# Optimization experiments

Hardware: AMD Instinct MI355X
Metric: run time of the kernel (lower is better)

## Reference

```python
"""Two-layer hybrid decoder trunk: parallel gated branches (Griffin-style merge) of a
causal multi-scale pooling mixer (PoolFormer-style) and causal stick-breaking attention,
each branch widened with a SiLU gate path (Mamba-block style), pre-RMSNorm, residual adds,
final RMSNorm.

Inputs:
  x           (BATCH, SEQ, D_MODEL)               residual stream
  norm_g      (DEPTH, D_MODEL)                    pre-mixer RMSNorm gains
  w_in        (DEPTH, D_MODEL, IN_WIDTH)          single combined input projection
  b_gate      (DEPTH, 2 * D_MODEL)                biases of the two per-channel branch gates
  pool_w      (DEPTH, N_POOL_GROUPS, POOL_GROUP, POOL_GROUP)  per-group linear maps
  pool_scale  (DEPTH, POOL_WIDTH)                 per-channel scale of the pooling mixer
  w_pool_up   (DEPTH, POOL_WIDTH, D_MODEL)        pooling branch -> D_MODEL
  w_attn_up   (DEPTH, ATTN_WIDTH, D_MODEL)        attention branch -> D_MODEL
  w_out       (DEPTH, D_MODEL, D_MODEL)           output projection after the gated merge
  final_g     (D_MODEL,)                          final RMSNorm gain
Output:
  (BATCH, SEQ, D_MODEL)
"""
import jax, jax.numpy as jnp
from jax import lax
import numpy as np

D_MODEL = 1024
BATCH = 4
SEQ = 8192
DEPTH = 2

POOL_WIDTH = D_MODEL // 2
POOL_WINDOWS = (2, 4, 8, 16)
N_POOL_GROUPS = len(POOL_WINDOWS)
POOL_GROUP = POOL_WIDTH // N_POOL_GROUPS
N_HEADS = 8
HEAD_DIM = 64
ATTN_WIDTH = N_HEADS * HEAD_DIM
Q_BLOCK = 128
IN_WIDTH = 2 * POOL_WIDTH + 4 * ATTN_WIDTH + 2 * D_MODEL
RMS_EPS = 1e-6


def rms_norm(x, g):
    xf = x.astype(jnp.float32)
    y = xf * lax.rsqrt(jnp.mean(xf * xf, axis=-1, keepdims=True) + RMS_EPS)
    return (y * g.astype(jnp.float32)).astype(x.dtype)


def multiscale_pool(u, w_group, scale):
    """u: (B, S, POOL_WIDTH). Group g takes the trailing causal mean over POOL_WINDOWS[g]
    positions (available positions only near the start) minus the token itself, then a
    per-group linear map and a per-channel scale."""
    B, S, _ = u.shape
    grp = u.astype(jnp.float32).reshape(B, S, N_POOL_GROUPS, POOL_GROUP)
    cs = jnp.cumsum(grp, axis=1)
    pos = jnp.arange(S)
    means = []
    for g, w in enumerate(POOL_WINDOWS):
        c = cs[:, :, g]
        prev = jnp.pad(c, ((0, 0), (w, 0), (0, 0)))[:, :S]
        cnt = jnp.minimum(pos + 1, w).astype(jnp.float32)[None, :, None]
        means.append((c - prev) / cnt)
    pooled = jnp.stack(means, axis=2) - grp
    mixed = jnp.einsum('bsgc,gcd->bsgd', pooled, w_group.astype(jnp.float32))
    return (mixed.reshape(B, S, POOL_WIDTH) * scale.astype(jnp.float32)).astype(u.dtype)


def stick_breaking_attention(q, k, v):
    """q, k, v: (B, S, H, Dh). A[t,s] = beta[t,s] * prod_{s<j<t} (1 - beta[t,j]),
    beta = sigmoid(q.k / sqrt(Dh)), strictly causal (s < t), no softmax, no positions.
    Swept over blocks of Q_BLOCK queries."""
    B, S, H, Dh = q.shape
    n_blocks = S // Q_BLOCK
    qb = q.reshape(B, n_blocks, Q_BLOCK, H, Dh).transpose(1, 0, 2, 3, 4)
    kf = k.astype(jnp.float32)
    vf = v.astype(jnp.float32)
    key_pos = jnp.arange(S)
    inv_sqrt_d = 1.0 / float(np.sqrt(Dh))

    def one_block(args):
        q_blk, blk = args
        logits = jnp.einsum('bqhd,bkhd->bhqk', q_blk.astype(jnp.float32), kf) * inv_sqrt_d
        q_pos = blk * Q_BLOCK + jnp.arange(Q_BLOCK)
        mask = (key_pos[None, :] < q_pos[:, None])[None, None]
        log_beta = jax.nn.log_sigmoid(logits)
        log_1m_beta = jnp.where(mask, jax.nn.log_sigmoid(-logits), 0.0)
        later = lax.cumsum(log_1m_beta, axis=3, reverse=True) - log_1m_beta
        wts = jnp.where(mask, jnp.exp(log_beta + later), 0.0)
        return jnp.einsum('bhqk,bkhd->bqhd', wts, vf)

    out = lax.map(one_block, (qb, jnp.arange(n_blocks)))
    return out.transpose(1, 0, 2, 3, 4).reshape(B, S, H, Dh).astype(q.dtype)


def setup_inputs(seed: int = 0) -> dict:
    key = jax.random.key(seed)
    ks = jax.random.split(key, 11)
    f32 = jnp.float32
    x = jax.random.normal(ks[0], (BATCH, SEQ, D_MODEL), f32)
    norm_g = 1.0 + 0.05 * jax.random.normal(ks[1], (DEPTH, D_MODEL), f32)
    w_in = jax.random.normal(ks[2], (DEPTH, D_MODEL, IN_WIDTH), f32) * D_MODEL ** -0.5
    b_gate = 0.01 * jax.random.normal(ks[3], (DEPTH, 2 * D_MODEL), f32)
    pool_w = jax.random.normal(ks[4], (DEPTH, N_POOL_GROUPS, POOL_GROUP, POOL_GROUP), f32) * POOL_GROUP ** -0.5
    pool_scale = 1.0 + 0.1 * jax.random.normal(ks[5], (DEPTH, POOL_WIDTH), f32)
    w_pool_up = jax.random.normal(ks[6], (DEPTH, POOL_WIDTH, D_MODEL), f32) * POOL_WIDTH ** -0.5
    w_attn_up = jax.random.normal(ks[7], (DEPTH, ATTN_WIDTH, D_MODEL), f32) * ATTN_WIDTH ** -0.5
    w_out = jax.random.normal(ks[8], (DEPTH, D_MODEL, D_MODEL), f32) * D_MODEL ** -0.5
    final_g = 1.0 + 0.05 * jax.random.normal(ks[9], (D_MODEL,), f32)
    return {"x": x, "norm_g": norm_g, "w_in": w_in, "b_gate": b_gate, "pool_w": pool_w,
            "pool_scale": pool_scale, "w_pool_up": w_pool_up, "w_attn_up": w_attn_up,
            "w_out": w_out, "final_g": final_g}


def reference(x, norm_g, w_in, b_gate, pool_w, pool_scale, w_pool_up, w_attn_up, w_out, final_g):
    B, S, D = x.shape
    splits = np.cumsum([POOL_WIDTH, POOL_WIDTH, ATTN_WIDTH, ATTN_WIDTH, ATTN_WIDTH, ATTN_WIDTH]).tolist()
    for l in range(DEPTH):
        h = rms_norm(x, norm_g[l])
        proj = jnp.einsum('bsd,de->bse', h, w_in[l])
        u_pool, z_pool, q, k, v, z_attn, gate_logits = jnp.split(proj, splits, axis=-1)
        y_pool = multiscale_pool(u_pool, pool_w[l], pool_scale[l]) * jax.nn.silu(z_pool)
        attn = stick_breaking_attention(q.reshape(B, S, N_HEADS, HEAD_DIM),
                                        k.reshape(B, S, N_HEADS, HEAD_DIM),
                                        v.reshape(B, S, N_HEADS, HEAD_DIM))
        y_attn = attn.reshape(B, S, ATTN_WIDTH) * jax.nn.silu(z_attn)
        gates = jax.nn.sigmoid(gate_logits + b_gate[l]).reshape(B, S, 2, D)
        merged = (gates[:, :, 0] * jnp.einsum('bsp,pd->bsd', y_pool, w_pool_up[l])
                  + gates[:, :, 1] * jnp.einsum('bsa,ad->bsd', y_attn, w_attn_up[l]))
        x = x + jnp.einsum('bsd,de->bse', merged, w_out[l])
    return rms_norm(x, final_g)
```

## Files before the change

### kernel.hip

```cpp
#include <hip/hip_runtime.h>
#include <hip/hip_cooperative_groups.h>
#include <cstdio>
#include <cstdint>
namespace cg = cooperative_groups;
namespace pg8 {
#define PG8_LAS __attribute__((address_space(3)))
typedef unsigned short bf16_t;
typedef short bf16x8 __attribute__((ext_vector_type(8)));
typedef float f32x4 __attribute__((ext_vector_type(4)));
typedef unsigned u32x4 __attribute__((ext_vector_type(4)));
constexpr int BM = 256, BK = 64, HALF = 128, HTB = HALF * BK * 2  , STAGE_BYTES = 8 * HTB, NXCD = 8, WGM = 8;

__host__ __device__ __forceinline__ int lds_byte(int r, int c) { const int st = (r >> 4) * 2 + (c >> 5), rr = r & 15, cc = c & 31, ob = rr * 64 + cc * 2; return st * 1024 + (ob ^ (((ob >> 9) & 1) << 5)); }
__host__ __device__ __forceinline__ void stage_rc(int b, int& R, int& C) { const int st = b / 1024, sb = b % 1024, swz = sb ^ (((sb >> 9) & 1) << 5); R = (st >> 1) * 16 + swz / 64; C = (st & 1) * 32 + (swz % 64) / 2; }
__host__ __device__ __forceinline__ int perm32(int rho) { const int n = rho >> 4, i = rho & 15; return 8 * (i >> 2) + 4 * n + (i & 3); }

struct Unit { int pm, pn; };
struct Gemm { const bf16_t* A; const bf16_t* Bt; int M, N, K, lda, ldb; };

struct StaticOrder {
    int nM, nN, nwg, G, c;
    __host__ __device__ void init(int M, int N, int G_, int c_) { nM = M / BM; nN = N / BM; nwg = nM * nN; G = G_; c = c_; }
    __host__ __device__ bool next(int i, Unit& u) const {
        const long L = (long)i * G + c; if (L >= nwg) return false;
        int wgid = (int)L; { const int q = nwg / NXCD, r = nwg % NXCD, xcd = wgid % NXCD, off = wgid / NXCD; wgid = (xcd < r ? xcd * (q + 1) : r * (q + 1) + (xcd - r) * q) + off; }
        const int nig = WGM * nN, gid = wgid / nig, fm = gid * WGM, gsz = (nM - fm) < WGM ? (nM - fm) : WGM;
        u.pm = fm + ((wgid % nig) % gsz); u.pn = (wgid % nig) / gsz; return true;
    }
    __device__ __forceinline__ void a_ready(const Unit&) const {}
    __device__ __forceinline__ void done(const Unit&) const {}
};

__device__ __forceinline__ unsigned cvt_pk_bf16(float lo, float hi) { unsigned r; asm volatile("v_cvt_pk_bf16_f32 %0, %1, %2" : "=v"(r) : "v"(lo), "v"(hi)); return r; }
typedef float f32x2 __attribute__((ext_vector_type(2)));
__device__ __forceinline__ float bf_lo(unsigned u) { return __uint_as_float(u << 16); }
__device__ __forceinline__ float bf_hi(unsigned u) { return __uint_as_float(u & 0xffff0000u); }
__device__ __forceinline__ float sigmoid_f(float v) { return __builtin_amdgcn_rcpf(1.0f + __builtin_amdgcn_exp2f(-1.4426950408889634f * v)); }
constexpr float RMS_EPS_F = 1e-6f;
constexpr float QSCALE = 0.125f * 1.4426950408889634f;

struct EpiProj {
    static constexpr bool PERM = true, AFTER_DRAIN = false;
    bf16_t *VP, *ZP, *Q, *K, *V, *ZA, *G; const float* ssp; const float* bgate;
    __device__ __forceinline__ void operator()(const f32x4 (&acc)[2][2][4][2], const Unit& u, int wr, int wc, int fr, int fq) const {
        const int pn = u.pn; bf16_t* base; int ld, mode, colt; float sc = 1.f;
        if (pn < 12) { const int seg = pn >> 1; colt = (pn & 1) * 256; ld = 512;
            base = seg == 0 ? VP : seg == 1 ? ZP : seg == 2 ? Q : seg == 3 ? K : seg == 4 ? V : ZA;
            mode = (seg == 1 || seg == 5) ? 1 : 0; if (seg == 2) sc = QSCALE; }
        else { base = G; colt = (pn - 12) * 256; ld = 2048; mode = 2; }
        const int row0 = u.pm * BM + wr * 64 + fr, col0 = colt + wc * 32 + 8 * fq;
        f32x4 bv[2][2];
#pragma unroll
        for (int bj = 0; bj < 2; ++bj)
#pragma unroll
            for (int n = 0; n < 2; ++n) bv[bj][n] = (mode == 2) ? *(const f32x4*)(bgate + col0 + bj * HALF + 4 * n) : (f32x4){0.f, 0.f, 0.f, 0.f};
#pragma unroll
        for (int ai = 0; ai < 2; ++ai)
#pragma unroll
            for (int m = 0; m < 4; ++m) { const int row = row0 + ai * HALF + m * 16;
                const f32x4* sp = (const f32x4*)(ssp + (size_t)row * 16); const f32x4 s0 = sp[0], s1 = sp[1], s2 = sp[2], s3 = sp[3];
                const f32x4 st = (s0 + s1) + (s2 + s3); const float ss = (st[0] + st[1]) + (st[2] + st[3]);
                const float rstd = __builtin_amdgcn_rsqf(ss * (1.0f / 1024.0f) + RMS_EPS_F) * sc;
                bf16_t* rowp = base + (size_t)row * ld + col0;
#pragma unroll
                for (int bj = 0; bj < 2; ++bj) { f32x4 v0 = acc[ai][bj][m][0] * rstd, v1 = acc[ai][bj][m][1] * rstd;
                    if (mode == 2) { v0 = v0 + bv[bj][0]; v1 = v1 + bv[bj][1];
#pragma unroll
                        for (int e = 0; e < 4; ++e) { v0[e] = sigmoid_f(v0[e]); v1[e] = sigmoid_f(v1[e]); } }
                    else if (mode == 1) {
#pragma unroll
                        for (int e = 0; e < 4; ++e) { v0[e] = v0[e] * sigmoid_f(v0[e]); v1[e] = v1[e] * sigmoid_f(v1[e]); } }
                    u32x4 w; w.x = cvt_pk_bf16(v0[0], v0[1]); w.y = cvt_pk_bf16(v0[2], v0[3]); w.z = cvt_pk_bf16(v1[0], v1[1]); w.w = cvt_pk_bf16(v1[2], v1[3]);
                    *(u32x4*)(rowp + bj * HALF) = w; } }
    }
};
template <int PASS> struct EpiMerge {
    static constexpr bool PERM = true, AFTER_DRAIN = false;
    bf16_t* MG; const bf16_t* G;
    __device__ __forceinline__ void operator()(const f32x4 (&acc)[2][2][4][2], const Unit& u, int wr, int wc, int fr, int fq) const {
        const int row0 = u.pm * BM + wr * 64 + fr, col0 = u.pn * BM + wc * 32 + 8 * fq;
#pragma unroll
        for (int ai = 0; ai < 2; ++ai)
#pragma unroll
            for (int m = 0; m < 4; ++m) { const int row = row0 + ai * HALF + m * 16;
#pragma unroll
                for (int bj = 0; bj < 2; ++bj) { const int col = col0 + bj * HALF;
                    const u32x4 gq = *(const u32x4*)(G + (size_t)row * 2048 + PASS * 1024 + col);
                    f32x4 v0 = acc[ai][bj][m][0], v1 = acc[ai][bj][m][1];
                    v0[0] *= bf_lo(gq.x); v0[1] *= bf_hi(gq.x); v0[2] *= bf_lo(gq.y); v0[3] *= bf_hi(gq.y);
                    v1[0] *= bf_lo(gq.z); v1[1] *= bf_hi(gq.z); v1[2] *= bf_lo(gq.w); v1[3] *= bf_hi(gq.w);
                    u32x4* mp = (u32x4*)(MG + (size_t)row * 1024 + col);
                    if (PASS == 1) { const u32x4 pq = *mp;
                        v0[0] += bf_lo(pq.x); v0[1] += bf_hi(pq.x); v0[2] += bf_lo(pq.y); v0[3] += bf_hi(pq.y);
                        v1[0] += bf_lo(pq.z); v1[1] += bf_hi(pq.z); v1[2] += bf_lo(pq.w); v1[3] += bf_hi(pq.w); }
                    u32x4 w; w.x = cvt_pk_bf16(v0[0], v0[1]); w.y = cvt_pk_bf16(v0[2], v0[3]); w.z = cvt_pk_bf16(v1[0], v1[1]); w.w = cvt_pk_bf16(v1[2], v1[3]);
                    *mp = w; } }
    }
};
struct EpiOut {
    static constexpr bool PERM = false, AFTER_DRAIN = false;
    const float* xin; float* xout; bf16_t* XG; const float* gnext; float* ssp; int write_xg;
    __device__ __forceinline__ void operator()(const f32x4 (&acc)[2][2][4][2], const Unit& u, int wr, int wc, int fr, int fq) const {
        typedef unsigned u32x2v __attribute__((ext_vector_type(2)));
        const int col0 = u.pn * BM + wc * 32 + 4 * fq;
#pragma unroll
        for (int ai = 0; ai < 2; ++ai)
#pragma unroll
            for (int m = 0; m < 4; ++m) { const int row = u.pm * BM + ai * HALF + wr * 64 + m * 16 + fr; const size_t off = (size_t)row * 1024 + col0; float ss = 0.f;
#pragma unroll
                for (int bj = 0; bj < 2; ++bj)
#pragma unroll
                    for (int n = 0; n < 2; ++n) { const int co = bj * HALF + n * 16;
                        const f32x4 v = *(const f32x4*)(xin + off + co) + acc[ai][bj][m][n];
                        *(f32x4*)(xout + off + co) = v; ss += (v[0] * v[0] + v[1] * v[1]) + (v[2] * v[2] + v[3] * v[3]);
                        if (write_xg) { const f32x4 gg = *(const f32x4*)(gnext + col0 + co); u32x2v w; w.x = cvt_pk_bf16(v[0] * gg[0], v[1] * gg[1]); w.y = cvt_pk_bf16(v[2] * gg[2], v[3] * gg[3]);
                            *(u32x2v*)(XG + off + co) = w; } }
                ss += __shfl_xor(ss, 16); ss += __shfl_xor(ss, 32);
                if (fq == 0) ssp[(size_t)row * 16 + u.pn * 4 + wc] = ss; }
    }
};
template <class Epi, class Sched, bool ALIGN_EPI = false, bool SP2 = false>
__device__ __forceinline__ void gemm_phase(PG8_LAS unsigned char* lds, const Gemm g_in, const Sched& S, const Epi& E) {
    Gemm g = g_in; asm volatile("" : "+s"(g.A), "+s"(g.Bt));
    int tid_ = threadIdx.x; asm volatile("" : "+v"(tid_));
    const int tid = tid_, wid = __builtin_amdgcn_readfirstlane(tid >> 6), lane = tid & 63, wr = wid >> 2, wc = wid & 3, fr = lane & 15, fq = lane >> 4;
    const int K = g.K, nt = K / BK;
    unsigned voffA[2], voffB[2];
#pragma unroll
    for (int i = 0; i < 2; ++i) { int R, C; stage_rc(tid * 16 + i * 8192, R, C); const int Rb = Epi::PERM ? ((R & ~31) + perm32(R & 31)) : R;
        voffA[i] = (unsigned)(R * g.lda + C) * 2u; voffB[i] = (unsigned)(Rb * g.ldb + C) * 2u; }
    const size_t kstep = (size_t)(BK * 2);
    const size_t hstepA = (size_t)HALF * g.lda * 2, hstepB = (size_t)HALF * g.ldb * 2;
    const size_t tstepA = 2 * hstepA, tstepB = 2 * hstepB;
    const unsigned ldsw = (unsigned)wid * 1024u;
    const int aoff = lds_byte(wr * 64 + fr, fq * 8), boff = lds_byte(wc * 32 + fr, fq * 8);
#define PG8_SA(b, h) (((b) * 2 + (h)) * HTB)
#define PG8_SB(b, h) ((4 + (b) * 2 + (h)) * HTB)
#define PG8_STAGE(bufoff, gbase, voff) do { _Pragma("unroll") for (int _i = 0; _i < 2; ++_i) \
        __builtin_amdgcn_global_load_lds((const unsigned*)((const char*)(gbase) + (voff)[_i]), (PG8_LAS unsigned*)(lds + (bufoff) + ldsw + _i * 8192), 16, 0, 0); } while (0)
#define PG8_LDA(dst, b, h) do { _Pragma("unroll") for (int m = 0; m < 4; ++m) _Pragma("unroll") for (int k = 0; k < 2; ++k) dst[m][k] = *(const PG8_LAS bf16x8*)(lds + PG8_SA(b, h) + aoff + m * 2048 + k * 1024); } while (0)
#define PG8_LDB(dst, b, h) do { _Pragma("unroll") for (int n = 0; n < 2; ++n) _Pragma("unroll") for (int k = 0; k < 2; ++k) dst[n][k] = *(const PG8_LAS bf16x8*)(lds + PG8_SB(b, h) + boff + n * 2048 + k * 1024); } while (0)
#define PG8_MMA(ai, bj, At, Bt) do { __builtin_amdgcn_s_setprio(1); _Pragma("unroll") for (int m = 0; m < 4; ++m) _Pragma("unroll") for (int n = 0; n < 2; ++n) _Pragma("unroll") for (int k = 0; k < 2; ++k) \
        acc[ai][bj][m][n] = __builtin_amdgcn_mfma_f32_16x16x32_bf16(Bt[n][k], At[m][k], acc[ai][bj][m][n], 0, 0, 0); __builtin_amdgcn_s_setprio(0); } while (0)
#define PG8_WAIT_V(n) asm volatile("s_waitcnt vmcnt(" #n ")" ::: "memory")
#define PG8_WAIT_L(n) asm volatile("s_waitcnt lgkmcnt(" #n ")" ::: "memory")
#define PG8_BAR __builtin_amdgcn_s_barrier()
#define PG8_SCHED __builtin_amdgcn_sched_barrier(0)
    Unit cur, nxt; int ui = 0;
    if (!S.next(0, cur)) return;
    f32x4 acc[2][2][4][2];
#pragma unroll
    for (int a = 0; a < 2; ++a)
#pragma unroll
        for (int b = 0; b < 2; ++b)
#pragma unroll
            for (int m = 0; m < 4; ++m)
#pragma unroll
                for (int n = 0; n < 2; ++n) acc[a][b][m][n] = (f32x4){0.f, 0.f, 0.f, 0.f};
    bf16x8 At[4][2], B0[2][2], B1[2][2];
    const char* cA = (const char*)g.A + (size_t)cur.pm * tstepA; const char* cB = (const char*)g.Bt + (size_t)cur.pn * tstepB;
    S.a_ready(cur);
    if constexpr (SP2) {
        PG8_STAGE(PG8_SB(0, 0), cB, voffB); PG8_STAGE(PG8_SB(0, 1), cB + hstepB, voffB); PG8_STAGE(PG8_SA(0, 0), cA, voffA); PG8_STAGE(PG8_SA(0, 1), cA + hstepA, voffA);
        if (wr == 1) PG8_BAR;
        PG8_WAIT_V(2); PG8_BAR;
        PG8_STAGE(PG8_SB(1, 0), cB + kstep, voffB); PG8_STAGE(PG8_SA(1, 0), cA + kstep, voffA); PG8_STAGE(PG8_SB(1, 1), cB + hstepB + kstep, voffB);
        PG8_WAIT_V(6); PG8_BAR;
    } else {
        PG8_STAGE(PG8_SB(0, 0), cB, voffB); PG8_STAGE(PG8_SA(0, 0), cA, voffA); PG8_STAGE(PG8_SB(0, 1), cB + hstepB, voffB); PG8_STAGE(PG8_SA(0, 1), cA + hstepA, voffA);
        if (wr == 1) PG8_BAR;
        PG8_WAIT_V(4); PG8_BAR;
        PG8_STAGE(PG8_SB(1, 0), cB + kstep, voffB); PG8_STAGE(PG8_SA(1, 0), cA + kstep, voffA); PG8_STAGE(PG8_SB(1, 1), cB + hstepB + kstep, voffB);
        PG8_WAIT_V(6); PG8_BAR;
    }
    for (;;) {
        const bool has_next = S.next(ui + 1, nxt);
        const char* nA = has_next ? (const char*)g.A + (size_t)nxt.pm * tstepA : cA; const char* nB = has_next ? (const char*)g.Bt + (size_t)nxt.pn * tstepB : cB;
        for (int t = 0; t < nt; t += 2) {
            const bool last = (t == nt - 2);
            const char* a1 = cA + (size_t)(t + 1) * kstep;
            const char* a2 = last ? nA : cA + (size_t)(t + 2) * kstep; const char* b2 = last ? nB : cB + (size_t)(t + 2) * kstep;
            const char* a3 = a2 + kstep; const char* b3 = b2 + kstep;
            if (last && has_next) S.a_ready(nxt);
            if constexpr (SP2) {
            PG8_LDB(B0, 0, 0); PG8_LDB(B1, 0, 1); PG8_SCHED; PG8_LDA(At, 0, 0); PG8_STAGE(PG8_SA(1, 1), a1 + hstepA, voffA);
            PG8_WAIT_V(8); PG8_WAIT_L(0); PG8_BAR; PG8_MMA(0, 0, At, B0); PG8_MMA(0, 1, At, B1); PG8_BAR; PG8_SCHED;
            PG8_LDA(At, 0, 1); PG8_STAGE(PG8_SB(0, 0), b2, voffB); PG8_STAGE(PG8_SB(0, 1), b2 + hstepB, voffB); PG8_STAGE(PG8_SA(0, 0), a2, voffA);
            PG8_WAIT_V(8); PG8_WAIT_L(0); PG8_BAR; PG8_MMA(1, 0, At, B0); PG8_MMA(1, 1, At, B1); PG8_BAR; PG8_SCHED;
            PG8_LDB(B0, 1, 0); PG8_LDB(B1, 1, 1); PG8_SCHED; PG8_LDA(At, 1, 0); PG8_STAGE(PG8_SA(0, 1), a2 + hstepA, voffA);
            PG8_WAIT_V(8); PG8_WAIT_L(0); PG8_BAR; PG8_MMA(0, 0, At, B0); PG8_MMA(0, 1, At, B1); PG8_BAR; PG8_SCHED;
            PG8_LDA(At, 1, 1); PG8_STAGE(PG8_SB(1, 0), b3, voffB); PG8_STAGE(PG8_SB(1, 1), b3 + hstepB, voffB); PG8_STAGE(PG8_SA(1, 0), a3, voffA);
            PG8_WAIT_V(8); PG8_WAIT_L(0); PG8_BAR; PG8_MMA(1, 0, At, B0); PG8_MMA(1, 1, At, B1); PG8_BAR; PG8_SCHED;
            } else {
            PG8_LDB(B0, 0, 0); PG8_SCHED; PG8_LDA(At, 0, 0); PG8_STAGE(PG8_SA(1, 1), a1 + hstepA, voffA);
            PG8_WAIT_L(8); PG8_BAR; PG8_WAIT_L(0); PG8_MMA(0, 0, At, B0); PG8_BAR; PG8_SCHED;
            PG8_LDB(B1, 0, 1); PG8_STAGE(PG8_SB(0, 0), b2, voffB);
            PG8_BAR; PG8_WAIT_L(0); PG8_MMA(0, 1, At, B1); PG8_BAR;
            PG8_LDA(At, 0, 1); PG8_STAGE(PG8_SA(0, 0), a2, voffA);
            PG8_BAR; PG8_WAIT_L(0); PG8_MMA(1, 0, At, B0); PG8_BAR; PG8_SCHED;
            PG8_STAGE(PG8_SB(0, 1), b2 + hstepB, voffB);
            PG8_WAIT_V(6); PG8_BAR; PG8_MMA(1, 1, At, B1); PG8_BAR;
            PG8_LDB(B0, 1, 0); PG8_SCHED; PG8_LDA(At, 1, 0); PG8_STAGE(PG8_SA(0, 1), a2 + hstepA, voffA);
            PG8_WAIT_L(8); PG8_BAR; PG8_WAIT_L(0); PG8_MMA(0, 0, At, B0); PG8_BAR; PG8_SCHED;
            PG8_LDB(B1, 1, 1); PG8_STAGE(PG8_SB(1, 0), b3, voffB);
            PG8_BAR; PG8_WAIT_L(0); PG8_MMA(0, 1, At, B1); PG8_BAR;
            PG8_LDA(At, 1, 1); PG8_STAGE(PG8_SA(1, 0), a3, voffA);
            PG8_BAR; PG8_WAIT_L(0); PG8_MMA(1, 0, At, B0); PG8_BAR; PG8_SCHED;
            PG8_STAGE(PG8_SB(1, 1), b3 + hstepB, voffB);
            PG8_WAIT_V(6); PG8_BAR; PG8_MMA(1, 1, At, B1); PG8_BAR;
            }
        }
        if constexpr (ALIGN_EPI) { if (wr == 0) PG8_BAR; }
        if constexpr (!Epi::AFTER_DRAIN) { int fr_ = fr, fq_ = fq; asm volatile("" : "+v"(fr_), "+v"(fq_));   E(acc, cur, wr, wc, fr_, fq_); S.done(cur); }
        if (!has_next) break;
#pragma unroll
        for (int a = 0; a < 2; ++a)
#pragma unroll
            for (int b = 0; b < 2; ++b)
#pragma unroll
                for (int m = 0; m < 4; ++m)
#pragma unroll
                    for (int n = 0; n < 2; ++n) acc[a][b][m][n] = (f32x4){0.f, 0.f, 0.f, 0.f};
        cur = nxt; cA = nA; cB = nB; ++ui;
        if constexpr (ALIGN_EPI) { if (wr == 1) PG8_BAR; }
    }
    PG8_WAIT_V(0);
    if constexpr (!ALIGN_EPI) { if (wr == 0) PG8_BAR; }
    PG8_BAR;
    if constexpr (Epi::AFTER_DRAIN) { E.fused(acc, cur, wr, wc, fr, fq, lds, wid, lane); S.done(cur); }
#undef PG8_SA
#undef PG8_SB
#undef PG8_STAGE
#undef PG8_LDA
#undef PG8_LDB
#undef PG8_MMA
#undef PG8_WAIT_V
#undef PG8_WAIT_L
#undef PG8_BAR
#undef PG8_SCHED
}
}
#define LAS __attribute__((address_space(3)))
typedef unsigned short bf16;
typedef unsigned v4u __attribute__((ext_vector_type(4)));
typedef unsigned v2u __attribute__((ext_vector_type(2)));
typedef float f32x4 __attribute__((ext_vector_type(4)));
typedef float f32x16 __attribute__((ext_vector_type(16)));
typedef short bf16x8 __attribute__((ext_vector_type(8)));
typedef short s16x4 __attribute__((ext_vector_type(4)));
constexpr int NB = 4, SEQ = 8192, DM = 1024, T = NB * SEQ, NIN = 5120, NH = 8;
constexpr size_t MiB = 1u << 20;
constexpr size_t WS_BAR = 0, BAR_ZERO_BYTES = 16384;
constexpr size_t WS_SSP = 1 * MiB;
constexpr size_t WS_W = 4 * MiB, W_LAYER = 14 * MiB;
constexpr size_t WS_XG = 32 * MiB;
constexpr size_t WS_VP = 96 * MiB, WS_ZP = 128 * MiB, WS_Q = 160 * MiB, WS_K = 192 * MiB, WS_V = 224 * MiB, WS_ZA = 256 * MiB;
constexpr size_t WS_G = 288 * MiB;
constexpr size_t WS_Y = 416 * MiB;
constexpr size_t WS_MG = WS_Q;
constexpr size_t WS_END = 480 * MiB;
constexpr int LDS_BYTES = 147456;
constexpr int LDS_MISC = 135168;
constexpr int NWAVES = 8, NTHREADS = 512;
constexpr int REP_P0 = 1, REP_P1 = 1, REP_P2 = 1, REP_P3A = 1, REP_SYNC = 1, REP_P3B = 1, REP_FIN = 1;

__device__ __forceinline__ unsigned f2bf(float f) { unsigned u = __builtin_bit_cast(unsigned, f); return (u + 0x7fffu + ((u >> 16) & 1u)) >> 16; }
__device__ __forceinline__ unsigned pk2(float lo, float hi) { return f2bf(lo) | (f2bf(hi) << 16); }
typedef float f32x2_t __attribute__((ext_vector_type(2))); typedef __bf16 bf16x2_t __attribute__((ext_vector_type(2)));
__device__ __forceinline__ unsigned cvtpk(float lo, float hi) { f32x2_t v = {lo, hi}; bf16x2_t b = __builtin_convertvector(v, bf16x2_t); return __builtin_bit_cast(unsigned, b); }
__device__ __forceinline__ float bflo(unsigned u) { return __uint_as_float(u << 16); }
__device__ __forceinline__ float bfhi(unsigned u) { return __uint_as_float(u & 0xffff0000u); }
__device__ __forceinline__ float wave_sum(float v) {
#pragma unroll
    for (int o = 1; o < 64; o <<= 1) v += __shfl_xor(v, o);
    return v;
}
#define LDS_WAIT() asm volatile("s_waitcnt lgkmcnt(0)" ::: "memory")

__device__ __forceinline__ void tr_item(const float* W, int ldw, bf16* WT, int ldt, int k0, int n0, int trow0, int tcol0, LAS float* scr, int lane) {
#pragma unroll 8
    for (int i = 0; i < 32; ++i) { const int kk = 2 * i + (lane >> 5); scr[kk * 33 + (lane & 31)] = W[(size_t)(k0 + kk) * ldw + n0 + (lane & 31)]; }
    LDS_WAIT();
    const int c = lane & 7;
#pragma unroll
    for (int j = 0; j < 4; ++j) { const int n = (lane >> 3) + 8 * j; const LAS float* s = scr + (8 * c) * 33 + n;
        v4u o; o.x = pk2(s[0 * 33], s[1 * 33]); o.y = pk2(s[2 * 33], s[3 * 33]); o.z = pk2(s[4 * 33], s[5 * 33]); o.w = pk2(s[6 * 33], s[7 * 33]);
        *(v4u*)(WT + (size_t)(trow0 + n) * ldt + tcol0 + 8 * c) = o; }
    LDS_WAIT();
}

#define RLX_AGENT __ATOMIC_RELAXED, __HIP_MEMORY_SCOPE_AGENT
#define XB_TMO      128
#define XB_XCNT(j)  (256  + 64 * (j))
#define XB_XSUB(j)  (1280 + 64 * (j))
#define XB_XGEN(j)  (2304 + 64 * (j))
#define XB_TOP      3328
#define XB_TOPGEN   3392
#define XCD_BAR_WORDS 3456
#define XB_SPIN_CAP (1u << 18)

__device__ __forceinline__ unsigned xb_ld(unsigned* p)              { return __hip_atomic_load(p, __ATOMIC_RELAXED, __HIP_MEMORY_SCOPE_AGENT); }
__device__ __forceinline__ unsigned xb_add(unsigned* p, unsigned v) { return __hip_atomic_fetch_add(p, v, __ATOMIC_RELAXED, __HIP_MEMORY_SCOPE_AGENT); }
__device__ __forceinline__ unsigned xb_xcc_id() { return (unsigned)__builtin_amdgcn_s_getreg((3 << 11) | 20) & 0xFu; }
#define XB_SPIN(cond, bar) do { unsigned _sp = 0; while (cond) { __builtin_amdgcn_s_sleep(1); \
    if ((++_sp & 255u) == 0u) { if (xb_ld(&(bar)[XB_TMO])) break; if (_sp > XB_SPIN_CAP) { atomicAdd(&(bar)[XB_TMO], 1u); break; } } } } while (0)

struct XcdBarrier {
    unsigned* bar; unsigned x;
    volatile LAS unsigned* st;
};

__device__ __forceinline__ XcdBarrier xcd_barrier_post(unsigned* bar, volatile LAS unsigned* st) {
    XcdBarrier b; b.bar = bar; b.x = xb_xcc_id(); b.st = st;
    if (threadIdx.x == 0) (void)xb_add(&bar[XB_XCNT(b.x)], 1u);
    return b;
}
__device__ __forceinline__ void xcd_barrier_complete(unsigned* bar, unsigned x, unsigned& nloc, unsigned& nx) {
    const unsigned G = gridDim.x * gridDim.y * gridDim.z;
    unsigned sum, cnt, mine, sp = 0u;
    for (;;) {
        sum = 0u; cnt = 0u; mine = 0u;
#pragma unroll
        for (unsigned j = 0; j < 16; ++j) { const unsigned c = xb_ld(&bar[XB_XCNT(j)]); sum += c; cnt += (c > 0u) ? 1u : 0u; mine = (j == x) ? c : mine; }
        if (sum == G) break;
        __builtin_amdgcn_s_sleep(1);
        if ((++sp & 255u) == 0u) { if (xb_ld(&bar[XB_TMO])) break; if (sp > XB_SPIN_CAP) { atomicAdd(&bar[XB_TMO], 1u); break; } }
    }
    nloc = mine > 0u ? mine : 1u; nx = cnt > 0u ? cnt : 1u;
}

__device__ __forceinline__ void xcd_barrier(const XcdBarrier& b) {
    asm volatile("s_waitcnt vmcnt(0)" ::: "memory");
    __syncthreads();
    if (threadIdx.x == 0) {
        unsigned* bar = b.bar;
        __builtin_amdgcn_s_waitcnt(0);
        unsigned nloc = b.st[0], nx = b.st[1];
        if (nloc == 0u) { xcd_barrier_complete(bar, b.x, nloc, nx); b.st[0] = nloc; b.st[1] = nx; }
        const unsigned old = xb_add(&bar[XB_XSUB(b.x)], 1u);
        const unsigned gen = old / nloc;
        if (old + 1u == (gen + 1u) * nloc) {
            __builtin_amdgcn_fence(__ATOMIC_RELEASE, "agent");
            asm volatile("s_waitcnt vmcnt(0)" ::: "memory");
            const unsigned og = xb_add(&bar[XB_TOP], 1u);
            const unsigned tg = og / nx;
            if (og + 1u == (tg + 1u) * nx) xb_add(&bar[XB_TOPGEN], 1u);
            else XB_SPIN(xb_ld(&bar[XB_TOPGEN]) == tg, bar);
            __builtin_amdgcn_fence(__ATOMIC_ACQUIRE, "agent");
            xb_add(&bar[XB_XGEN(b.x)], 1u);
            asm volatile("s_waitcnt vmcnt(0)" ::: "memory");
        } else {
            XB_SPIN(xb_ld(&bar[XB_XGEN(b.x)]) == gen, bar);
            __builtin_amdgcn_fence(__ATOMIC_ACQUIRE, "agent");
            asm volatile("s_waitcnt vmcnt(0)" ::: "memory");
        }
    }
    __syncthreads();
}
constexpr int VPITCH = 144;
constexpr float SB_EXIT = 160.0f;
__device__ __forceinline__ int crow(int r, int hi) { return (r & 3) + 8 * (r >> 2) + 4 * hi; }
__device__ __forceinline__ s16x4 vtr(const LAS unsigned char* p) { typedef short v4i16_t __attribute__((ext_vector_type(4)));
    return __builtin_bit_cast(s16x4, __builtin_amdgcn_ds_read_tr16_b64_v4i16((LAS v4i16_t*)p)); }
__device__ __forceinline__ void attn_unit(const bf16* __restrict__ Q, const bf16* __restrict__ K, const bf16* __restrict__ V, const bf16* __restrict__ ZA, bf16* __restrict__ Y,
                                          int b, int h, int qt, LAS unsigned char* vl, int lane) {
    const int j = lane & 31, hi = lane >> 5;
    const size_t row0 = (size_t)b * SEQ + (size_t)qt * 32;
    const bf16* qp = Q + (row0 + j) * 512 + h * 64 + 8 * hi;
    bf16x8 qf[4];
#pragma unroll
    for (int s = 0; s < 4; ++s) qf[s] = *(const bf16x8*)(qp + 16 * s);
    f32x16 o0, o1;
#pragma unroll
    for (int r = 0; r < 16; ++r) { o0[r] = 0.f; o1[r] = 0.f; }
    float carry = 0.f;
    const int blk = (lane >> 4) & 1, q4 = (lane & 15) >> 2, p4 = lane & 3;
    const unsigned trb = (unsigned)((4 * hi + q4) * VPITCH + (16 * blk + 4 * p4) * 2);
    const unsigned vwb = (unsigned)((lane >> 3) * VPITCH + (lane & 7) * 16);
    for (int kt = qt; kt >= 0; --kt) {
        const size_t krow0 = (size_t)b * SEQ + (size_t)kt * 32;
        const bf16* kp = K + (krow0 + j) * 512 + h * 64 + 8 * hi;
        bf16x8 kf[4];
#pragma unroll
        for (int s = 0; s < 4; ++s) kf[s] = *(const bf16x8*)(kp + 16 * s);
        const bf16* vp = V + (krow0 + (lane >> 3)) * 512 + h * 64 + (lane & 7) * 8;
        v4u vv[4];
#pragma unroll
        for (int i = 0; i < 4; ++i) vv[i] = *(const v4u*)(vp + (size_t)i * 8 * 512);
        f32x16 sc;
#pragma unroll
        for (int r = 0; r < 16; ++r) sc[r] = 0.f;
#pragma unroll
        for (int s = 0; s < 4; ++s) sc = __builtin_amdgcn_mfma_f32_32x32x16_bf16(kf[s], qf[s], sc, 0, 0, 0);
        asm volatile("" ::: "memory");
#pragma unroll
        for (int i = 0; i < 4; ++i) *(LAS v4u*)(vl + vwb + i * 8 * VPITCH) = vv[i];
        asm volatile("" ::: "memory");
        const bool diag = (kt == qt);
        float sp[16];
#pragma unroll
        for (int r = 0; r < 16; ++r) { const float z = sc[r]; const float e = __builtin_amdgcn_exp2f(-__builtin_fabsf(z));
            float x = __builtin_fmaxf(z, 0.f) + __builtin_amdgcn_logf(1.0f + e);
            if (diag && crow(r, hi) >= j) x = 0.f; sp[r] = x; }
        float R[4], Rp[4], Tt[4];
#pragma unroll
        for (int a = 0; a < 4; ++a) { R[a] = (sp[4 * a] + sp[4 * a + 1]) + (sp[4 * a + 2] + sp[4 * a + 3]); Rp[a] = __shfl_xor(R[a], 32); Tt[a] = R[a] + Rp[a]; }
        float suf = carry; float w[16];
#pragma unroll
        for (int a = 3; a >= 0; --a) { const float base = suf + (hi == 0 ? Rp[a] : 0.f);
            const float c3 = base + sp[4 * a + 3], c2 = c3 + sp[4 * a + 2], c1 = c2 + sp[4 * a + 1], c0 = c1 + sp[4 * a];
            w[4 * a + 3] = __builtin_amdgcn_exp2f(sc[4 * a + 3] - c3); w[4 * a + 2] = __builtin_amdgcn_exp2f(sc[4 * a + 2] - c2);
            w[4 * a + 1] = __builtin_amdgcn_exp2f(sc[4 * a + 1] - c1); w[4 * a] = __builtin_amdgcn_exp2f(sc[4 * a] - c0);
            suf += Tt[a]; }
        carry = suf;
        if (diag) {
#pragma unroll
            for (int r = 0; r < 16; ++r) if (crow(r, hi) >= j) w[r] = 0.f; }
        bf16x8 pf[2];
#pragma unroll
        for (int s = 0; s < 2; ++s) { v4u p; p.x = cvtpk(w[8 * s], w[8 * s + 1]); p.y = cvtpk(w[8 * s + 2], w[8 * s + 3]); p.z = cvtpk(w[8 * s + 4], w[8 * s + 5]); p.w = cvtpk(w[8 * s + 6], w[8 * s + 7]);
            pf[s] = __builtin_bit_cast(bf16x8, p); }
#pragma unroll
        for (int s = 0; s < 2; ++s) {
            { const s16x4 lo = vtr(vl + trb + (16 * s) * VPITCH), hh = vtr(vl + trb + (16 * s + 8) * VPITCH);
              const bf16x8 vf = (bf16x8){lo[0], lo[1], lo[2], lo[3], hh[0], hh[1], hh[2], hh[3]};
              o0 = __builtin_amdgcn_mfma_f32_32x32x16_bf16(vf, pf[s], o0, 0, 0, 0); }
            { const s16x4 lo = vtr(vl + trb + (16 * s) * VPITCH + 64), hh = vtr(vl + trb + (16 * s + 8) * VPITCH + 64);
              const bf16x8 vf = (bf16x8){lo[0], lo[1], lo[2], lo[3], hh[0], hh[1], hh[2], hh[3]};
              o1 = __builtin_amdgcn_mfma_f32_32x32x16_bf16(vf, pf[s], o1, 0, 0, 0); }
        }
        asm volatile("" ::: "memory");
        if (__ballot(carry < SB_EXIT) == 0ull) break;
    }
    const size_t zrow = (row0 + j) * 512 + h * 64, yrow = (row0 + j) * 1024 + 512 + h * 64;
#pragma unroll
    for (int a = 0; a < 4; ++a) { const int d0 = 8 * a + 4 * hi;
        { const v2u zz = *(const v2u*)(ZA + zrow + d0); v2u o; o.x = cvtpk(o0[4 * a] * bflo(zz.x), o0[4 * a + 1] * bfhi(zz.x)); o.y = cvtpk(o0[4 * a + 2] * bflo(zz.y), o0[4 * a + 3] * bfhi(zz.y));
          *(v2u*)(Y + yrow + d0) = o; }
        { const v2u zz = *(const v2u*)(ZA + zrow + 32 + d0); v2u o; o.x = cvtpk(o1[4 * a] * bflo(zz.x), o1[4 * a + 1] * bfhi(zz.x)); o.y = cvtpk(o1[4 * a + 2] * bflo(zz.y), o1[4 * a + 3] * bfhi(zz.y));
          *(v2u*)(Y + yrow + 32 + d0) = o; } }
}

__device__ __forceinline__ void unpack8(const v4u q, float (&f)[8]) { f[0] = bflo(q.x); f[1] = bfhi(q.x); f[2] = bflo(q.y); f[3] = bfhi(q.y); f[4] = bflo(q.z); f[5] = bfhi(q.z); f[6] = bflo(q.w); f[7] = bfhi(q.w); }
__device__ __forceinline__ void pool_task(const bf16* __restrict__ VP, const bf16* __restrict__ ZP, bf16* __restrict__ Y, int task) {
    const int chunk = task & 63, tb = task >> 6, g = chunk >> 4, w = 2 << g;
    const int t0 = tb * 64, pos0 = t0 & (SEQ - 1);
    const bf16* vp = VP + (size_t)t0 * 512 + chunk * 8; const bf16* zp = ZP + (size_t)t0 * 512 + chunk * 8; bf16* yp = Y + (size_t)t0 * 1024 + chunk * 8;
    float s[8];
#pragma unroll
    for (int e = 0; e < 8; ++e) s[e] = 0.f;
    for (int jj = 1; jj < w; ++jj) if (pos0 - jj >= 0) { float f[8]; unpack8(*(const v4u*)(vp - (ptrdiff_t)jj * 512), f);
#pragma unroll
        for (int e = 0; e < 8; ++e) s[e] += f[e]; }
#pragma unroll 4
    for (int t = 0; t < 64; ++t) { const int pos = pos0 + t;
        float v[8], z[8]; unpack8(*(const v4u*)(vp + (size_t)t * 512), v); unpack8(*(const v4u*)(zp + (size_t)t * 512), z);
        const float inv = 1.0f / (float)(pos + 1 < w ? pos + 1 : w);
        float y[8];
#pragma unroll
        for (int e = 0; e < 8; ++e) { s[e] += v[e]; y[e] = (s[e] * inv - v[e]) * z[e]; }
        v4u o; o.x = cvtpk(y[0], y[1]); o.y = cvtpk(y[2], y[3]); o.z = cvtpk(y[4], y[5]); o.w = cvtpk(y[6], y[7]);
        *(v4u*)(yp + (size_t)t * 1024) = o;
        if (pos + 1 >= w) { float f[8]; unpack8(*(const v4u*)(vp + (ptrdiff_t)(t + 1 - w) * 512), f);
#pragma unroll
            for (int e = 0; e < 8; ++e) s[e] -= f[e]; }
    }
}

struct Args { const float* in[10]; float* out; unsigned char* ws; };
__global__ void __launch_bounds__(NTHREADS, 2) fwd_megakernel(Args args) {
    extern __shared__ __attribute__((aligned(16))) unsigned char lds_raw[];
    LAS unsigned char* lds = (LAS unsigned char*)lds_raw;
    cg::grid_group grid = cg::this_grid();
    const int tid = threadIdx.x, lane = tid & 63, wave = __builtin_amdgcn_readfirstlane(tid >> 6);
    const int G = gridDim.x, bx = blockIdx.x, vcu = (G % 8 == 0) ? (bx % 8) * (G / 8) + bx / 8 : bx;
    const int gw = vcu * NWAVES + wave, NGW = G * NWAVES;
    volatile LAS unsigned* MISC = (volatile LAS unsigned*)(lds + LDS_MISC);
    if (tid < 4) MISC[tid] = 0u;
    __syncthreads();
    const XcdBarrier bar = xcd_barrier_post((unsigned*)(args.ws + WS_BAR), MISC);
    const float* x = args.in[0]; const float* norm_g = args.in[1]; const float* w_in = args.in[2]; const float* b_gate = args.in[3]; const float* pool_w = args.in[4];
    const float* pool_scale = args.in[5]; const float* w_pool_up = args.in[6]; const float* w_attn_up = args.in[7]; const float* w_out = args.in[8]; const float* final_g = args.in[9];
    float* out = args.out; unsigned char* ws = args.ws;
    float* SSP = (float*)(ws + WS_SSP);
    bf16* XG = (bf16*)(ws + WS_XG); bf16* VP = (bf16*)(ws + WS_VP); bf16* ZP = (bf16*)(ws + WS_ZP); bf16* Qb = (bf16*)(ws + WS_Q); bf16* Kb = (bf16*)(ws + WS_K);
    bf16* Vb = (bf16*)(ws + WS_V); bf16* ZA = (bf16*)(ws + WS_ZA); bf16* Gt = (bf16*)(ws + WS_G); bf16* Yb = (bf16*)(ws + WS_Y); bf16* MG = (bf16*)(ws + WS_MG);

#pragma nounroll
    for (int rep = 0; rep < REP_P0; ++rep) {
        LAS float* PW = (LAS float*)lds; LAS float* WI = (LAS float*)(lds + 65536);
        for (int it = vcu; it < 256; it += G) {
            const int l = it >> 7, g = (it >> 5) & 3, k0 = (it & 31) * 32;
            const float* pw = pool_w + ((size_t)l * 4 + g) * 16384; const float* wi = w_in + (size_t)l * DM * NIN + (size_t)k0 * NIN + g * 128;
            __syncthreads();
#pragma unroll 4
            for (int i = 0; i < 32; ++i) PW[tid + 512 * i] = pw[tid + 512 * i];
#pragma unroll
            for (int i = 0; i < 8; ++i) { const int idx = tid + 512 * i; WI[idx] = wi[(size_t)(idx >> 7) * NIN + (idx & 127)]; }
            __syncthreads();
            const int d = tid & 127, kq = tid >> 7; float acc[8];
#pragma unroll
            for (int e = 0; e < 8; ++e) acc[e] = 0.f;
            for (int c = 0; c < 128; ++c) { const float p = PW[c * 128 + d];
#pragma unroll
                for (int e = 0; e < 8; ++e) acc[e] += WI[(kq * 8 + e) * 128 + c] * p; }
            const float sc = pool_scale[l * 512 + g * 128 + d];
            v4u o; o.x = pk2(acc[0] * sc, acc[1] * sc); o.y = pk2(acc[2] * sc, acc[3] * sc); o.z = pk2(acc[4] * sc, acc[5] * sc); o.w = pk2(acc[6] * sc, acc[7] * sc);
            bf16* wt = (bf16*)(ws + WS_W + (size_t)l * W_LAYER);
            *(v4u*)(wt + (size_t)(g * 128 + d) * 1024 + k0 + kq * 8) = o;
        }
        __syncthreads();
        LAS float* scr = (LAS float*)(lds + wave * 16384);
        for (int it = gw; it < 6656; it += NGW) {
            const int l = it / 3328; int r = it % 3328;
            bf16* win_t = (bf16*)(ws + WS_W + (size_t)l * W_LAYER); bf16* wpa_t = win_t + (size_t)NIN * 1024; bf16* wout_t = wpa_t + (size_t)1024 * 1024;
            if (r < 2304) { const int kb = r / 144, nb = r % 144; tr_item(w_in + (size_t)l * DM * NIN, NIN, win_t, 1024, kb * 64, 512 + nb * 32, 512 + nb * 32, kb * 64, scr, lane); continue; } r -= 2304;
            if (r < 256) { const int kb = r / 32, nb = r % 32; tr_item(w_pool_up + (size_t)l * 512 * 1024, 1024, wpa_t, 1024, kb * 64, nb * 32, nb * 32, kb * 64, scr, lane); continue; } r -= 256;
            if (r < 256) { const int kb = r / 32, nb = r % 32; tr_item(w_attn_up + (size_t)l * 512 * 1024, 1024, wpa_t, 1024, kb * 64, nb * 32, nb * 32, 512 + kb * 64, scr, lane); continue; } r -= 256;
            { const int kb = r / 32, nb = r % 32; tr_item(w_out + (size_t)l * 1024 * 1024, 1024, wout_t, 1024, kb * 64, nb * 32, nb * 32, kb * 64, scr, lane); }
        }
        for (int m = gw; m < T; m += NGW) {
            const f32x4* xr = (const f32x4*)(x + (size_t)m * DM) + lane; const f32x4* gr = (const f32x4*)norm_g + lane;
            f32x4 v[4]; float s = 0.f;
#pragma unroll
            for (int jx = 0; jx < 4; ++jx) { v[jx] = xr[64 * jx]; s += (v[jx][0] * v[jx][0] + v[jx][1] * v[jx][1]) + (v[jx][2] * v[jx][2] + v[jx][3] * v[jx][3]); }
            s = wave_sum(s);
            v2u* o8 = (v2u*)(XG + (size_t)m * DM) + lane;
#pragma unroll
            for (int jx = 0; jx < 4; ++jx) { const f32x4 gg = gr[64 * jx]; v2u o; o.x = pk2(v[jx][0] * gg[0], v[jx][1] * gg[1]); o.y = pk2(v[jx][2] * gg[2], v[jx][3] * gg[3]); o8[64 * jx] = o; }
            if (lane < 16) SSP[(size_t)m * 16 + lane] = (lane == 0) ? s : 0.f;
        }
    }
    grid.sync();

    for (int l = 0; l < 2; ++l) {
        const bf16* win_t = (const bf16*)(ws + WS_W + (size_t)l * W_LAYER); const bf16* wpa_t = win_t + (size_t)NIN * 1024; const bf16* wout_t = wpa_t + (size_t)1024 * 1024;
#pragma nounroll
        for (int rep = 0; rep < REP_P1; ++rep) {   pg8::Gemm g{XG, win_t, T, NIN, DM, DM, DM}; pg8::StaticOrder S; S.init(T, NIN, G, bx);
            pg8::EpiProj E{VP, ZP, Qb, Kb, Vb, ZA, Gt, SSP, b_gate + l * 2048};
            pg8::gemm_phase<pg8::EpiProj, pg8::StaticOrder, true, true>(lds, g, S, E); }
#pragma nounroll
        for (int rep = 0; rep < REP_SYNC; ++rep) xcd_barrier(bar);
#pragma nounroll
        for (int rep = 0; rep < REP_P2; ++rep) {   LAS unsigned char* vl = lds + wave * 8192;
            for (int u = gw; u < NB * NH * (SEQ / 32); u += NGW) { const int qt = u & 255, bh = u >> 8; attn_unit(Qb, Kb, Vb, ZA, Yb, bh >> 3, bh & 7, qt, vl, lane); }
            for (int task = vcu * NTHREADS + tid; task < (T / 64) * 64; task += G * NTHREADS) pool_task(VP, ZP, Yb, task); }
        xcd_barrier(bar);
#pragma nounroll
        for (int rep = 0; rep < REP_P3A; ++rep) {   pg8::StaticOrder S; S.init(T, DM, G, bx);
            { pg8::Gemm g{Yb, wpa_t, T, DM, 512, 1024, 1024}; pg8::EpiMerge<0> E{MG, Gt}; pg8::gemm_phase<pg8::EpiMerge<0>, pg8::StaticOrder, true, true>(lds, g, S, E); }
            { pg8::Gemm g{Yb + 512, wpa_t + 512, T, DM, 512, 1024, 1024}; pg8::EpiMerge<1> E{MG, Gt}; pg8::gemm_phase<pg8::EpiMerge<1>, pg8::StaticOrder, true, true>(lds, g, S, E); } }
        xcd_barrier(bar);
#pragma nounroll
        for (int rep = 0; rep < (l == 0 ? REP_P3B : 1); ++rep) {   pg8::Gemm g{MG, wout_t, T, DM, DM, DM, DM}; pg8::StaticOrder S; S.init(T, DM, G, bx);
            pg8::EpiOut E{l == 0 ? x : (const float*)out, out, XG, norm_g + 1024, SSP, l == 0 ? 1 : 0};
            pg8::gemm_phase<pg8::EpiOut, pg8::StaticOrder, true, true>(lds, g, S, E); }
        xcd_barrier(bar);
    }
#pragma nounroll
    for (int rep = 0; rep < REP_FIN; ++rep)
    for (int m = gw; m < T; m += NGW) {
        float ss = SSP[(size_t)m * 16 + (lane & 15)];
        ss += __shfl_xor(ss, 1); ss += __shfl_xor(ss, 2); ss += __shfl_xor(ss, 4); ss += __shfl_xor(ss, 8);
        const float rstd = __builtin_amdgcn_rsqf(ss * (1.0f / 1024.0f) + 1e-6f);
        f32x4* xr = (f32x4*)(out + (size_t)m * DM) + lane; const f32x4* gr = (const f32x4*)final_g + lane;
        f32x4* xw = (rep == REP_FIN - 1) ? xr : (f32x4*)((float*)(ws + WS_G) + (size_t)m * DM) + lane;
#pragma unroll
        for (int jx = 0; jx < 4; ++jx) { const f32x4 v = xr[64 * jx]; xw[64 * jx] = v * rstd * gr[64 * jx]; }
    }
}

extern "C" void kernel_launch(void* const* d_in, const int* in_sizes, int n_in, void* d_out, int out_size, void* d_ws, size_t ws_size, hipStream_t stream) {
    static int grid = 0;
    if (grid == 0) {
        if (n_in != 10 || in_sizes[0] != T * DM || out_size != T * DM || ws_size < WS_END) { fprintf(stderr, "kernel_launch: unexpected shapes / workspace (ws %zu, need %zu)\n", ws_size, (size_t)WS_END); grid = -1; return; }
        int dev = 0, cus = 0, per_cu = 0;
        hipGetDevice(&dev); hipDeviceGetAttribute(&cus, hipDeviceAttributeMultiprocessorCount, dev);
        hipFuncSetAttribute((const void*)fwd_megakernel, hipFuncAttributeMaxDynamicSharedMemorySize, LDS_BYTES);
        hipOccupancyMaxActiveBlocksPerMultiprocessor(&per_cu, (const void*)fwd_megakernel, NTHREADS, LDS_BYTES);
        if (per_cu < 1) { fprintf(stderr, "kernel_launch: occupancy query says %d blocks per CU\n", per_cu); per_cu = 1; }
        grid = cus * per_cu;
    }
    if (grid < 0) return;
    if (hipMemsetAsync((char*)d_ws + WS_BAR, 0, BAR_ZERO_BYTES, stream) != hipSuccess) { fprintf(stderr, "kernel_launch: memset of the barrier words failed\n"); return; }
    Args a{};
    for (int i = 0; i < 10; ++i) a.in[i] = (const float*)d_in[i];
    a.out = (float*)d_out; a.ws = (unsigned char*)d_ws;
    void* kargs[] = {&a};
    hipError_t e = hipLaunchCooperativeKernel((const void*)fwd_megakernel, dim3(grid), dim3(NTHREADS), kargs, LDS_BYTES, stream);
    if (e != hipSuccess) fprintf(stderr, "cooperative launch failed: %s (grid %d)\n", hipGetErrorString(e), grid);
}
```

Baseline: 1.645 ms.

## Prefetch K/V, use multiplicative stick-breaking, wave-level pool tasks, shuffle-reduced RMS sums

The attention loop now keeps a running product of (1 - beta) instead of a log-space suffix sum, which replaces log/softplus with one exp2 and a reciprocal per score. It also double-buffers the next K/V tile in registers so the loads overlap the current tile's MFMA and weight math. The early-exit test moves to a product threshold at the smallest normal float. The pooling mixer is rewritten as per-wave tasks that hold a register window of W+7 rows, and the projection epilogue loads one quarter of the sum-of-squares partials per lane and combines them with cross-lane shuffles. The trade-offs are higher register pressure from the prefetch and window buffers, and slightly different rounding and cutoff behaviour in the stick-breaking weights.

Measured after the change: 1.531 ms. 1.07x faster.

```diff
diff --git a/kernel.hip b/kernel.hip
--- a/kernel.hip
+++ b/kernel.hip
@@ -58,8 +58,8 @@
         for (int ai = 0; ai < 2; ++ai)
 #pragma unroll
             for (int m = 0; m < 4; ++m) { const int row = row0 + ai * HALF + m * 16;
-                const f32x4* sp = (const f32x4*)(ssp + (size_t)row * 16); const f32x4 s0 = sp[0], s1 = sp[1], s2 = sp[2], s3 = sp[3];
-                const f32x4 st = (s0 + s1) + (s2 + s3); const float ss = (st[0] + st[1]) + (st[2] + st[3]);
+                const f32x4 st = *((const f32x4*)(ssp + (size_t)row * 16) + fq);
+                float ss = (st[0] + st[1]) + (st[2] + st[3]); ss += __shfl_xor(ss, 16); ss += __shfl_xor(ss, 32);
                 const float rstd = __builtin_amdgcn_rsqf(ss * (1.0f / 1024.0f) + RMS_EPS_F) * sc;
                 bf16_t* rowp = base + (size_t)row * ld + col0;
 #pragma unroll
@@ -358,7 +358,7 @@
     __syncthreads();
 }
 constexpr int VPITCH = 144;
-constexpr float SB_EXIT = 160.0f;
+constexpr float SB_EXIT = 1.17549435e-38f;
 __device__ __forceinline__ int crow(int r, int hi) { return (r & 3) + 8 * (r >> 2) + 4 * hi; }
 __device__ __forceinline__ s16x4 vtr(const LAS unsigned char* p) { typedef short v4i16_t __attribute__((ext_vector_type(4)));
     return __builtin_bit_cast(s16x4, __builtin_amdgcn_ds_read_tr16_b64_v4i16((LAS v4i16_t*)p)); }
@@ -373,20 +373,25 @@
     f32x16 o0, o1;
 #pragma unroll
     for (int r = 0; r < 16; ++r) { o0[r] = 0.f; o1[r] = 0.f; }
-    float carry = 0.f;
+    float pc = 1.0f;
     const int blk = (lane >> 4) & 1, q4 = (lane & 15) >> 2, p4 = lane & 3;
     const unsigned trb = (unsigned)((4 * hi + q4) * VPITCH + (16 * blk + 4 * p4) * 2);
     const unsigned vwb = (unsigned)((lane >> 3) * VPITCH + (lane & 7) * 16);
+    const bf16* kp = K + ((size_t)b * SEQ + (size_t)qt * 32 + j) * 512 + h * 64 + 8 * hi;
+    const bf16* vp = V + ((size_t)b * SEQ + (size_t)qt * 32 + (lane >> 3)) * 512 + h * 64 + (lane & 7) * 8;
+    bf16x8 kf[4], kfn[4]; v4u vv[4], vvn[4];
+#pragma unroll
+    for (int s = 0; s < 4; ++s) kf[s] = *(const bf16x8*)(kp + 16 * s);
+#pragma unroll
+    for (int i = 0; i < 4; ++i) vv[i] = *(const v4u*)(vp + (size_t)i * 8 * 512);
     for (int kt = qt; kt >= 0; --kt) {
-        const size_t krow0 = (size_t)b * SEQ + (size_t)kt * 32;
-        const bf16* kp = K + (krow0 + j) * 512 + h * 64 + 8 * hi;
-        bf16x8 kf[4];
-#pragma unroll
-        for (int s = 0; s < 4; ++s) kf[s] = *(const bf16x8*)(kp + 16 * s);
-        const bf16* vp = V + (krow0 + (lane >> 3)) * 512 + h * 64 + (lane & 7) * 8;
-        v4u vv[4];
-#pragma unroll
-        for (int i = 0; i < 4; ++i) vv[i] = *(const v4u*)(vp + (size_t)i * 8 * 512);
+        if (kt > 0) {
+            kp -= 32 * 512; vp -= 32 * 512;
+#pragma unroll
+            for (int s = 0; s < 4; ++s) kfn[s] = *(const bf16x8*)(kp + 16 * s);
+#pragma unroll
+            for (int i = 0; i < 4; ++i) vvn[i] = *(const v4u*)(vp + (size_t)i * 8 * 512);
+        }
         f32x16 sc;
 #pragma unroll
         for (int r = 0; r < 16; ++r) sc[r] = 0.f;
@@ -397,25 +402,25 @@
         for (int i = 0; i < 4; ++i) *(LAS v4u*)(vl + vwb + i * 8 * VPITCH) = vv[i];
         asm volatile("" ::: "memory");
         const bool diag = (kt == qt);
-        float sp[16];
-#pragma unroll
-        for (int r = 0; r < 16; ++r) { const float z = sc[r]; const float e = __builtin_amdgcn_exp2f(-__builtin_fabsf(z));
-            float x = __builtin_fmaxf(z, 0.f) + __builtin_amdgcn_logf(1.0f + e);
-            if (diag && crow(r, hi) >= j) x = 0.f; sp[r] = x; }
-        float R[4], Rp[4], Tt[4];
-#pragma unroll
-        for (int a = 0; a < 4; ++a) { R[a] = (sp[4 * a] + sp[4 * a + 1]) + (sp[4 * a + 2] + sp[4 * a + 3]); Rp[a] = __shfl_xor(R[a], 32); Tt[a] = R[a] + Rp[a]; }
-        float suf = carry; float w[16];
-#pragma unroll
-        for (int a = 3; a >= 0; --a) { const float base = suf + (hi == 0 ? Rp[a] : 0.f);
-            const float c3 = base + sp[4 * a + 3], c2 = c3 + sp[4 * a + 2], c1 = c2 + sp[4 * a + 1], c0 = c1 + sp[4 * a];
-            w[4 * a + 3] = __builtin_amdgcn_exp2f(sc[4 * a + 3] - c3); w[4 * a + 2] = __builtin_amdgcn_exp2f(sc[4 * a + 2] - c2);
-            w[4 * a + 1] = __builtin_amdgcn_exp2f(sc[4 * a + 1] - c1); w[4 * a] = __builtin_amdgcn_exp2f(sc[4 * a] - c0);
-            suf += Tt[a]; }
-        carry = suf;
+        float be[16], om[16];
+#pragma unroll
+        for (int r = 0; r < 16; ++r) { const float e = __builtin_amdgcn_exp2f(-__builtin_fmaxf(sc[r], -126.0f)); const float bb = __builtin_amdgcn_rcpf(1.0f + e);
+            be[r] = bb; om[r] = e * bb; }
         if (diag) {
 #pragma unroll
-            for (int r = 0; r < 16; ++r) if (crow(r, hi) >= j) w[r] = 0.f; }
+            for (int r = 0; r < 16; ++r) if (crow(r, hi) >= j) { be[r] = 0.f; om[r] = 1.0f; } }
+        float Rp[4], Tt[4];
+#pragma unroll
+        for (int a = 0; a < 4; ++a) { const float R = (om[4 * a] * om[4 * a + 1]) * (om[4 * a + 2] * om[4 * a + 3]); Rp[a] = __shfl_xor(R, 32); Tt[a] = R * Rp[a]; }
+        float suf = pc; float w[16];
+#pragma unroll
+        for (int a = 3; a >= 0; --a) { float c = (hi == 0) ? suf * Rp[a] : suf;
+            w[4 * a + 3] = be[4 * a + 3] * c; c *= om[4 * a + 3];
+            w[4 * a + 2] = be[4 * a + 2] * c; c *= om[4 * a + 2];
+            w[4 * a + 1] = be[4 * a + 1] * c; c *= om[4 * a + 1];
+            w[4 * a] = be[4 * a] * c;
+            suf *= Tt[a]; }
+        pc = suf;
         bf16x8 pf[2];
 #pragma unroll
         for (int s = 0; s < 2; ++s) { v4u p; p.x = cvtpk(w[8 * s], w[8 * s + 1]); p.y = cvtpk(w[8 * s + 2], w[8 * s + 3]); p.z = cvtpk(w[8 * s + 4], w[8 * s + 5]); p.w = cvtpk(w[8 * s + 6], w[8 * s + 7]);
@@ -430,7 +435,9 @@
               o1 = __builtin_amdgcn_mfma_f32_32x32x16_bf16(vf, pf[s], o1, 0, 0, 0); }
         }
         asm volatile("" ::: "memory");
-        if (__ballot(carry < SB_EXIT) == 0ull) break;
+        if (__ballot(pc >= SB_EXIT) == 0ull) break;
+#pragma unroll
+        for (int s = 0; s < 4; ++s) { kf[s] = kfn[s]; vv[s] = vvn[s]; }
     }
     const size_t zrow = (row0 + j) * 512 + h * 64, yrow = (row0 + j) * 1024 + 512 + h * 64;
 #pragma unroll
@@ -442,29 +449,31 @@
 }
 
 __device__ __forceinline__ void unpack8(const v4u q, float (&f)[8]) { f[0] = bflo(q.x); f[1] = bfhi(q.x); f[2] = bflo(q.y); f[3] = bfhi(q.y); f[4] = bflo(q.z); f[5] = bfhi(q.z); f[6] = bflo(q.w); f[7] = bfhi(q.w); }
-__device__ __forceinline__ void pool_task(const bf16* __restrict__ VP, const bf16* __restrict__ ZP, bf16* __restrict__ Y, int task) {
-    const int chunk = task & 63, tb = task >> 6, g = chunk >> 4, w = 2 << g;
-    const int t0 = tb * 64, pos0 = t0 & (SEQ - 1);
-    const bf16* vp = VP + (size_t)t0 * 512 + chunk * 8; const bf16* zp = ZP + (size_t)t0 * 512 + chunk * 8; bf16* yp = Y + (size_t)t0 * 1024 + chunk * 8;
+template <int W> __device__ __forceinline__ void pool_wave_task(const bf16* __restrict__ VP, const bf16* __restrict__ ZP, bf16* __restrict__ Y, int g, int tblk, int lane) {
+    const int t0 = tblk * 32 + (lane >> 4) * 8, pos0 = t0 & (SEQ - 1), ch = g * 128 + (lane & 15) * 8;
+    const bf16* vp = VP + (size_t)t0 * 512 + ch; const bf16* zp = ZP + (size_t)t0 * 512 + ch; bf16* yp = Y + (size_t)t0 * 1024 + ch;
+    v4u hv[W + 7], zv[8];
+#pragma unroll
+    for (int i = 0; i < W + 7; ++i) { const int off = i - (W - 1); hv[i] = (pos0 + off >= 0) ? *(const v4u*)(vp + (ptrdiff_t)off * 512) : (v4u){0u, 0u, 0u, 0u}; }
+#pragma unroll
+    for (int t = 0; t < 8; ++t) zv[t] = *(const v4u*)(zp + (size_t)t * 512);
     float s[8];
 #pragma unroll
     for (int e = 0; e < 8; ++e) s[e] = 0.f;
-    for (int jj = 1; jj < w; ++jj) if (pos0 - jj >= 0) { float f[8]; unpack8(*(const v4u*)(vp - (ptrdiff_t)jj * 512), f);
+#pragma unroll
+    for (int i = 0; i < W - 1; ++i) { float f[8]; unpack8(hv[i], f);
 #pragma unroll
         for (int e = 0; e < 8; ++e) s[e] += f[e]; }
-#pragma unroll 4
-    for (int t = 0; t < 64; ++t) { const int pos = pos0 + t;
-        float v[8], z[8]; unpack8(*(const v4u*)(vp + (size_t)t * 512), v); unpack8(*(const v4u*)(zp + (size_t)t * 512), z);
-        const float inv = 1.0f / (float)(pos + 1 < w ? pos + 1 : w);
-        float y[8];
+#pragma unroll
+    for (int t = 0; t < 8; ++t) { float v[8], z[8], y[8]; unpack8(hv[W - 1 + t], v); unpack8(zv[t], z);
+        const int cnt = (pos0 + t + 1 < W) ? pos0 + t + 1 : W; const float inv = __builtin_amdgcn_rcpf((float)cnt);
 #pragma unroll
         for (int e = 0; e < 8; ++e) { s[e] += v[e]; y[e] = (s[e] * inv - v[e]) * z[e]; }
         v4u o; o.x = cvtpk(y[0], y[1]); o.y = cvtpk(y[2], y[3]); o.z = cvtpk(y[4], y[5]); o.w = cvtpk(y[6], y[7]);
         *(v4u*)(yp + (size_t)t * 1024) = o;
-        if (pos + 1 >= w) { float f[8]; unpack8(*(const v4u*)(vp + (ptrdiff_t)(t + 1 - w) * 512), f);
-#pragma unroll
-            for (int e = 0; e < 8; ++e) s[e] -= f[e]; }
-    }
+        float f[8]; unpack8(hv[t], f);
+#pragma unroll
+        for (int e = 0; e < 8; ++e) s[e] -= f[e]; }
 }
 
 struct Args { const float* in[10]; float* out; unsigned char* ws; };
@@ -543,8 +552,11 @@
         for (int rep = 0; rep < REP_SYNC; ++rep) xcd_barrier(bar);
 #pragma nounroll
         for (int rep = 0; rep < REP_P2; ++rep) {   LAS unsigned char* vl = lds + wave * 8192;
-            for (int u = gw; u < NB * NH * (SEQ / 32); u += NGW) { const int qt = u & 255, bh = u >> 8; attn_unit(Qb, Kb, Vb, ZA, Yb, bh >> 3, bh & 7, qt, vl, lane); }
-            for (int task = vcu * NTHREADS + tid; task < (T / 64) * 64; task += G * NTHREADS) pool_task(VP, ZP, Yb, task); }
+            int ln = lane; asm volatile("" : "+v"(ln));
+            for (int u = gw; u < NB * NH * (SEQ / 32); u += NGW) { const int qt = u & 255, bh = u >> 8; attn_unit(Qb, Kb, Vb, ZA, Yb, bh >> 3, bh & 7, qt, vl, ln); }
+            for (int wt = gw; wt < (T / 32) * 4; wt += NGW) { const int g = wt & 3, tblk = wt >> 2;
+                if (g == 0) pool_wave_task<2>(VP, ZP, Yb, 0, tblk, ln); else if (g == 1) pool_wave_task<4>(VP, ZP, Yb, 1, tblk, ln);
+                else if (g == 2) pool_wave_task<8>(VP, ZP, Yb, 2, tblk, ln); else pool_wave_task<16>(VP, ZP, Yb, 3, tblk, ln); } }
         xcd_barrier(bar);
 #pragma nounroll
         for (int rep = 0; rep < REP_P3A; ++rep) {   pg8::StaticOrder S; S.init(T, DM, G, bx);
```
